# Kernel optimization log

Hardware: AMD Instinct MI355X
Metric: run time of the kernel (lower is better)

## Reference

```python
import math
import jax, jax.numpy as jnp
from jax import lax

D_MODEL = 2048
BATCH = 4
SEQ = 2048
DEPTH = 1
DEC_BATCH = 128
DEC_SEQ = 8

D_MIX = D_MODEL
SSD_WIDTH = D_MIX // 2
SSD_HEADDIM = 64
SSD_HEADS = SSD_WIDTH // SSD_HEADDIM
SSD_GROUPS = 2
SSD_STATE = 128
SSD_CHUNK = 128
CONV_K = 4
CONV_DIM = SSD_WIDTH + 2 * SSD_GROUPS * SSD_STATE
GM_WIDTH = D_MIX - SSD_WIDTH
GM_HEAD = 128
GM_HEADS = GM_WIDTH // GM_HEAD
GM_CHUNK = 128
D_FF = 4 * D_MODEL
D_IN_PROJ = SSD_WIDTH + CONV_DIM + SSD_HEADS + 2 * GM_WIDTH
ALPHA = (2.0 * DEPTH) ** 0.25
BETA = (8.0 * DEPTH) ** -0.25
LN_EPS = 1e-5


def layer_norm(x, g, b):
    xf = x.astype(jnp.float32)
    mu = jnp.mean(xf, -1, keepdims=True)
    var = jnp.mean(jnp.square(xf - mu), -1, keepdims=True)
    return ((xf - mu) * lax.rsqrt(var + LN_EPS) * g + b).astype(x.dtype)


def gated_group_rmsnorm(y, z, g):
    h = (y * jax.nn.silu(z)).astype(jnp.float32)
    shp = h.shape
    h = h.reshape(shp[:-1] + (SSD_GROUPS, shp[-1] // SSD_GROUPS))
    h = h * lax.rsqrt(jnp.mean(h * h, -1, keepdims=True) + LN_EPS)
    return (h.reshape(shp) * g).astype(y.dtype)


def causal_dwconv(xbc, buf, w, b):
    xp = jnp.concatenate([buf.astype(xbc.dtype), xbc], axis=1)
    y = lax.conv_general_dilated(xp, w[:, None, :].astype(xbc.dtype), window_strides=(1,), padding='VALID',
                                 dimension_numbers=('NWC', 'WIO', 'NWC'), feature_group_count=xbc.shape[-1])
    return jax.nn.silu(y + b), xp[:, -(CONV_K - 1):]


def ssd_scan(x, dt, A, Bm, Cm, D, s0):
    b, L, H, P = x.shape
    q = math.gcd(L, SSD_CHUNK)
    nc = L // q
    rep = H // SSD_GROUPS
    f32 = jnp.float32
    xc = x.astype(f32).reshape(b, nc, q, H, P)
    dtc = dt.astype(f32).reshape(b, nc, q, H)
    Bh = jnp.repeat(Bm.astype(f32), rep, axis=2).reshape(b, nc, q, H, -1)
    Ch = jnp.repeat(Cm.astype(f32), rep, axis=2).reshape(b, nc, q, H, -1)
    acum = jnp.cumsum(dtc * A.astype(f32), axis=2)
    seg = acum[:, :, :, None, :] - acum[:, :, None, :, :]
    causal = jnp.tril(jnp.ones((q, q), bool))[:, :, None]
    decay = jnp.exp(jnp.where(causal, seg, -jnp.inf))
    xdt = xc * dtc[..., None]
    scores = jnp.einsum('bcihn,bcjhn->bcijh', Ch, Bh) * decay
    y_diag = jnp.einsum('bcijh,bcjhp->bcihp', scores, xdt)
    decay_end = jnp.exp(acum[:, :, -1:, :] - acum)
    chunk_states = jnp.einsum('bcjhn,bcjhp->bchpn', Bh * decay_end[..., None], xdt)
    chunk_decay = jnp.exp(acum[:, :, -1, :])

    def step(s, inp):
        st, dc = inp
        return dc[:, :, None, None] * s + st, s

    s_final, s_in = lax.scan(step, s0.astype(f32),
                             (jnp.moveaxis(chunk_states, 1, 0), jnp.moveaxis(chunk_decay, 1, 0)))
    s_in = jnp.moveaxis(s_in, 0, 1)
    y_off = jnp.einsum('bcihn,bchpn->bcihp', Ch, s_in) * jnp.exp(acum)[..., None]
    y = y_diag + y_off + D.astype(f32)[:, None] * xc
    return y.reshape(b, L, H, P).astype(x.dtype), s_final.astype(s0.dtype)


def chunk_spatial_gate(u, v, ln_g, ln_b, w_s, b_s):
    b, L, _ = u.shape
    q = min(GM_CHUNK, L)
    nc = L // q
    u = jax.nn.gelu(u)
    v = layer_norm(jax.nn.gelu(v), ln_g, ln_b)
    w = jnp.where(jnp.tril(jnp.ones((q, q), bool)), w_s[:, :q, :q], 0.0)
    vc = v.reshape(b, nc, q, GM_HEADS, GM_HEAD)
    mixed = jnp.einsum('hij,bcjhd->bcihd', w, vc) + jnp.transpose(b_s[:, :q])[None, None, :, :, None]
    return u * mixed.reshape(b, L, GM_WIDTH).astype(u.dtype), v


def hybrid_mixer(h, conv_buf, ssm_state, w_in, conv_w, conv_b, dt_bias, a_log, d_skip, ssd_norm_g,
                 gm_ln_g, gm_ln_b, gm_w_s, gm_b_s, w_out):
    b, L, _ = h.shape
    proj = h @ w_in
    i1 = SSD_WIDTH
    i2 = i1 + CONV_DIM
    i3 = i2 + SSD_HEADS
    i4 = i3 + GM_WIDTH
    z, xbc, dt_raw, u, v = jnp.split(proj, [i1, i2, i3, i4], axis=-1)
    xbc, new_buf = causal_dwconv(xbc, conv_buf, conv_w, conv_b)
    xs, Bm, Cm = jnp.split(xbc, [SSD_WIDTH, SSD_WIDTH + SSD_GROUPS * SSD_STATE], axis=-1)
    dt = jax.nn.softplus((dt_raw + dt_bias).astype(jnp.float32))
    A = -jnp.exp(a_log.astype(jnp.float32))
    y, s_new = ssd_scan(xs.reshape(b, L, SSD_HEADS, SSD_HEADDIM), dt, A,
                        Bm.reshape(b, L, SSD_GROUPS, SSD_STATE), Cm.reshape(b, L, SSD_GROUPS, SSD_STATE),
                        d_skip, ssm_state)
    y_ssd = gated_group_rmsnorm(y.reshape(b, L, SSD_WIDTH), z, ssd_norm_g)
    y_gm, v_rows = chunk_spatial_gate(u, v, gm_ln_g, gm_ln_b, gm_w_s, gm_b_s)
    out = jnp.concatenate([y_ssd, y_gm], axis=-1) @ w_out
    return out, new_buf, s_new, v_rows


def decoder_layer(x, c, conv_buf, ssm_state, w_mod, b_mod, w_in, conv_w, conv_b, dt_bias, a_log, d_skip,
                  ssd_norm_g, gm_ln_g, gm_ln_b, gm_w_s, gm_b_s, w_out, ln_mix_g, ln_mix_b,
                  w_ff1, w_ff2, ln_ffn_g, ln_ffn_b):
    mod = (jax.nn.silu(c) @ w_mod + b_mod)[:, None, :]
    sh_m, sc_m, g_m, sh_f, sc_f, g_f = jnp.split(mod, 6, axis=-1)
    h = x * (1 + sc_m) + sh_m
    mix, new_buf, s_new, v_rows = hybrid_mixer(h, conv_buf, ssm_state, w_in, conv_w, conv_b, dt_bias, a_log,
                                               d_skip, ssd_norm_g, gm_ln_g, gm_ln_b, gm_w_s, gm_b_s, w_out)
    x = layer_norm(ALPHA * x + (1 + g_m) * mix, ln_mix_g, ln_mix_b)
    h = x * (1 + sc_f) + sh_f
    f = jnp.square(jax.nn.relu(h @ w_ff1)) @ w_ff2
    x = layer_norm(ALPHA * x + (1 + g_f) * f, ln_ffn_g, ln_ffn_b)
    return x, new_buf, s_new, v_rows


def setup_inputs(seed: int = 0) -> dict:
    key = jax.random.key(seed)
    ks = iter(jax.random.split(key, 40))
    f32 = jnp.float32

    def nrm(shape, s):
        return jax.random.normal(next(ks), shape, f32) * s

    dt0 = jnp.exp(jax.random.uniform(next(ks), (DEPTH, SSD_HEADS), f32, math.log(1e-3), math.log(1e-1)))
    dt_bias = dt0 + jnp.log(-jnp.expm1(-dt0))
    a_log = jnp.log(jax.random.uniform(next(ks), (DEPTH, SSD_HEADS), f32, 1.0, 16.0))
    return {
        "x_prompt": nrm((BATCH, SEQ, D_MODEL), 1.0),
        "x_sample": nrm((DEC_BATCH, DEC_SEQ, D_MODEL), 1.0),
        "state_ssm": nrm((DEPTH, DEC_BATCH, SSD_HEADS, SSD_HEADDIM, SSD_STATE), 0.5),
        "state_conv": nrm((DEPTH, DEC_BATCH, CONV_K - 1, CONV_DIM), 1.0),
        "c_prompt": nrm((BATCH, D_MODEL), 1.0),
        "c_sample": nrm((DEC_BATCH, D_MODEL), 1.0),
        "ln_in_g": 1.0 + nrm((D_MODEL,), 0.02),
        "ln_in_b": nrm((D_MODEL,), 0.02),
        "w_mod": nrm((DEPTH, D_MODEL, 6 * D_MODEL), 0.5 * D_MODEL ** -0.5),
        "b_mod": nrm((DEPTH, 6 * D_MODEL), 0.02),
        "w_in": nrm((DEPTH, D_MODEL, D_IN_PROJ), D_MODEL ** -0.5),
        "conv_w": nrm((DEPTH, CONV_K, CONV_DIM), CONV_K ** -0.5),
        "conv_b": nrm((DEPTH, CONV_DIM), 0.02),
        "dt_bias": dt_bias,
        "a_log": a_log,
        "d_skip": 1.0 + nrm((DEPTH, SSD_HEADS), 0.02),
        "ssd_norm_g": 1.0 + nrm((DEPTH, SSD_WIDTH), 0.02),
        "gm_ln_g": 1.0 + nrm((DEPTH, GM_WIDTH), 0.02),
        "gm_ln_b": nrm((DEPTH, GM_WIDTH), 0.02),
        "gm_w_s": nrm((DEPTH, GM_HEADS, GM_CHUNK, GM_CHUNK), GM_CHUNK ** -0.5),
        "gm_b_s": 1.0 + nrm((DEPTH, GM_HEADS, GM_CHUNK), 0.02),
        "w_out": nrm((DEPTH, D_MIX, D_MODEL), BETA * D_MIX ** -0.5),
        "ln_mix_g": 1.0 + nrm((DEPTH, D_MODEL), 0.02),
        "ln_mix_b": nrm((DEPTH, D_MODEL), 0.02),
        "w_ff1": nrm((DEPTH, D_MODEL, D_FF), D_MODEL ** -0.5),
        "w_ff2": nrm((DEPTH, D_FF, D_MODEL), BETA * D_FF ** -0.5),
        "ln_ffn_g": 1.0 + nrm((DEPTH, D_MODEL), 0.02),
        "ln_ffn_b": nrm((DEPTH, D_MODEL), 0.02),
    }


def reference(x_prompt, x_sample, state_ssm, state_conv, c_prompt, c_sample, ln_in_g, ln_in_b,
              w_mod, b_mod, w_in, conv_w, conv_b, dt_bias, a_log, d_skip, ssd_norm_g, gm_ln_g, gm_ln_b,
              gm_w_s, gm_b_s, w_out, ln_mix_g, ln_mix_b, w_ff1, w_ff2, ln_ffn_g, ln_ffn_b):
    bp = x_prompt.shape[0]
    xp = layer_norm(x_prompt, ln_in_g, ln_in_b)
    xs = layer_norm(x_sample, ln_in_g, ln_in_b)
    ssm_p, conv_p, ssm_s, conv_s, v_s = [], [], [], [], []
    for l in range(DEPTH):
        prm = (w_mod[l], b_mod[l], w_in[l], conv_w[l], conv_b[l], dt_bias[l], a_log[l], d_skip[l],
               ssd_norm_g[l], gm_ln_g[l], gm_ln_b[l], gm_w_s[l], gm_b_s[l], w_out[l], ln_mix_g[l], ln_mix_b[l],
               w_ff1[l], w_ff2[l], ln_ffn_g[l], ln_ffn_b[l])
        zero_buf = jnp.zeros((bp, CONV_K - 1, CONV_DIM), xp.dtype)
        zero_ssm = jnp.zeros((bp, SSD_HEADS, SSD_HEADDIM, SSD_STATE), state_ssm.dtype)
        xp, buf_p, s_p, _ = decoder_layer(xp, c_prompt, zero_buf, zero_ssm, *prm)
        xs, buf_s, s_s, v_rows = decoder_layer(xs, c_sample, state_conv[l], state_ssm[l], *prm)
        ssm_p.append(s_p)
        conv_p.append(buf_p)
        ssm_s.append(s_s)
        conv_s.append(buf_s)
        v_s.append(v_rows)
    return (xp, xs, jnp.stack(ssm_p), jnp.stack(conv_p), jnp.stack(ssm_s), jnp.stack(conv_s), jnp.stack(v_s))
```

## Files before the change

kernel.hip:

```cpp
#include <hip/hip_runtime.h>
#include <cstdio>
#include <cstdint>
namespace pg8 {
#define PG8_LAS __attribute__((address_space(3)))
typedef unsigned short bf16_t;
typedef short bf16x8 __attribute__((ext_vector_type(8)));
typedef float f32x4 __attribute__((ext_vector_type(4)));
typedef unsigned u32x4 __attribute__((ext_vector_type(4)));
constexpr int BM = 256, BK = 64, HALF = 128, HTB = HALF * BK * 2  , STAGE_BYTES = 8 * HTB, NXCD = 8, WGM = 8;

__host__ __device__ __forceinline__ int lds_byte(int r, int c) { const int st = (r >> 4) * 2 + (c >> 5), rr = r & 15, cc = c & 31, ob = rr * 64 + cc * 2; return st * 1024 + (ob ^ (((ob >> 9) & 1) << 5)); }
__host__ __device__ __forceinline__ void stage_rc(int b, int& R, int& C) { const int st = b / 1024, sb = b % 1024, swz = sb ^ (((sb >> 9) & 1) << 5); R = (st >> 1) * 16 + swz / 64; C = (st & 1) * 32 + (swz % 64) / 2; }
__host__ __device__ __forceinline__ int perm32(int rho) { const int n = rho >> 4, i = rho & 15; return 8 * (i >> 2) + 4 * n + (i & 3); }

struct Unit { int pm, pn, kt0, nkt, slab; };
struct Gemm { const bf16_t* A; const bf16_t* Bt; int M, N, K, pad; };

struct StaticOrder {
    int nM, nN, nwg, G, c, nktf;
    __host__ __device__ void init(int M, int N, int G_, int c_, int K) { nM = M / BM; nN = N / BM; nwg = nM * nN; G = G_; c = c_; nktf = K / BK; }
    __host__ __device__ bool next(int i, Unit& u) const {
        const long L = (long)i * G + c; if (L >= nwg) return false;
        int wgid = (int)L; { const int q = nwg / NXCD, r = nwg % NXCD, xcd = wgid % NXCD, off = wgid / NXCD; wgid = (xcd < r ? xcd * (q + 1) : r * (q + 1) + (xcd - r) * q) + off; }
        const int nig = WGM * nN, gid = wgid / nig, fm = gid * WGM, gsz = (nM - fm) < WGM ? (nM - fm) : WGM;
// ... 334 lines not shown
        __builtin_amdgcn_s_waitcnt(0);
        unsigned nloc = b.st[0], nx = b.st[1];
        if (nloc == 0u) { xcd_barrier_complete(bar, b.x, nloc, nx); b.st[0] = nloc; b.st[1] = nx; }
        const unsigned old = xb_add(&bar[XB_XSUB(b.x)], 1u);
        const unsigned gen = old / nloc;
        if (old + 1u == (gen + 1u) * nloc) {
            __builtin_amdgcn_fence(__ATOMIC_RELEASE, "agent");
            asm volatile("s_waitcnt vmcnt(0)" ::: "memory");
            const unsigned og = xb_add(&bar[XB_TOP], 1u);
            const unsigned tg = og / nx;
            if (og + 1u == (tg + 1u) * nx) xb_add(&bar[XB_TOPGEN], 1u);
            else XB_SPIN(xb_ld(&bar[XB_TOPGEN]) == tg, bar);
            __builtin_amdgcn_fence(__ATOMIC_ACQUIRE, "agent");
            xb_add(&bar[XB_XGEN(b.x)], 1u);
            asm volatile("s_waitcnt vmcnt(0)" ::: "memory");
        } else {
            XB_SPIN(xb_ld(&bar[XB_XGEN(b.x)]) == gen, bar);
            __builtin_amdgcn_fence(__ATOMIC_ACQUIRE, "agent");
            asm volatile("s_waitcnt vmcnt(0)" ::: "memory");
        }
    }
    __syncthreads();
}


struct Args { const float* in[28]; float* out; unsigned char* ws; };
struct VB { int vt, id, n; LAS float* scr; };

__device__ __forceinline__ float vb_sum(float v, LAS float* red, int vt) {
    v = wave_sum(v);
    __syncthreads();
    if ((vt & 63) == 0) red[vt >> 6] = v;
    __syncthreads();
    return (red[0] + red[1]) + (red[2] + red[3]);
}


typedef short bf16x8 __attribute__((ext_vector_type(8)));
typedef unsigned u32x4 __attribute__((ext_vector_type(4)));
typedef unsigned u32x2 __attribute__((ext_vector_type(2)));
constexpr int LDT = 136;
constexpr int SSD_IMG = 128 * LDT * 2;
constexpr int SSD_XT = 256 * LDT * 2;
__device__ __forceinline__ unsigned pk_bf16(float lo, float hi) { unsigned r; asm volatile("v_cvt_pk_bf16_f32 %0, %1, %2" : "=v"(r) : "v"(lo), "v"(hi)); return r; }
__device__ __forceinline__ float fast_silu(float a) { return a * __builtin_amdgcn_rcpf(1.f + __expf(-a)); }

// ... 949 lines not shown
    const int c = lane & 7;
#pragma unroll
    for (int j = 0; j < 4; ++j) { const int n = (lane >> 3) + 8 * j; const LAS float* s = scr + (8 * c) * 33 + n;
        u32x4 o; o.x = pk_bf16(s[0 * 33], s[1 * 33]); o.y = pk_bf16(s[2 * 33], s[3 * 33]); o.z = pk_bf16(s[4 * 33], s[5 * 33]); o.w = pk_bf16(s[6 * 33], s[7 * 33]);
        *(u32x4*)(WT + (size_t)(n0 + n) * K + k0 + 8 * c) = o; }
    asm volatile("s_waitcnt lgkmcnt(0)" ::: "memory");
}
constexpr int MOD_LDW = 136, MOD_WBUF = 48 * MOD_LDW * 2;
__device__ __forceinline__ void mod_item(LAS unsigned char* lds, int item, const bf16* __restrict__ csilu, const float* __restrict__ w_mod, const float* __restrict__ b_mod, float* __restrict__ mod) {
    int tid = threadIdx.x; asm volatile("" : "+v"(tid)); const int wid = __builtin_amdgcn_readfirstlane(tid >> 6), lane = tid & 63, fr = lane & 15, fq = lane >> 4;
    const int n0 = 48 * item;
    __syncthreads();
    const bool stg = tid < 384;
    const int sn4 = tid % 12, skq = tid / 12;
    const float* wsrc = w_mod + (size_t)(4 * skq) * NMOD + n0 + 4 * sn4;
    f32x4 pre[4][4];
    if (stg) {
#pragma unroll
        for (int u = 0; u < 4; ++u)
#pragma unroll
            for (int j = 0; j < 4; ++j) pre[u][j] = __builtin_nontemporal_load((const f32x4*)(wsrc + (size_t)(128 * u + j) * NMOD)); }
    constexpr int ALD = 136, ABUF = 132 * ALD * 2;
    LAS unsigned char* abase = lds + 2 * MOD_WBUF;
    u32x4 areg[5];
#define MOD_ALOAD(kcn) do { _Pragma("unroll") for (int i_ = 0; i_ < 5; ++i_) { const int p_ = tid + 512 * i_; if (p_ < 132 * 16) areg[i_] = *(const u32x4*)(csilu + (size_t)(p_ >> 4) * DM + 128 * (kcn) + 8 * (p_ & 15)); } } while (0)
    MOD_ALOAD(0);
    f32x4 acc[3], acc9[3];
#pragma unroll
    for (int nt = 0; nt < 3; ++nt) { acc[nt] = (f32x4){0.f, 0.f, 0.f, 0.f}; acc9[nt] = (f32x4){0.f, 0.f, 0.f, 0.f}; }
#pragma unroll 1
    for (int kc4 = 0; kc4 < 16; kc4 += 4) {
#pragma unroll
      for (int u = 0; u < 4; ++u) { const int kc = kc4 + u;
        LAS bf16* Wb = (LAS bf16*)(lds + (u & 1) * MOD_WBUF); LAS bf16* Ab = (LAS bf16*)(abase + (u & 1) * ABUF);
#pragma unroll
        for (int i_ = 0; i_ < 5; ++i_) { const int p_ = tid + 512 * i_; if (p_ < 132 * 16) *(LAS u32x4*)(Ab + (p_ >> 4) * ALD + 8 * (p_ & 15)) = areg[i_]; }
        if (kc < 15) MOD_ALOAD(kc + 1);
        if (stg) {
#pragma unroll
            for (int e = 0; e < 4; ++e) { u32x2 w; w.x = pk_bf16(pre[u][0][e], pre[u][1][e]); w.y = pk_bf16(pre[u][2][e], pre[u][3][e]); *(LAS u32x2*)(Wb + (4 * sn4 + e) * MOD_LDW + 4 * skq) = w; }
            if (kc < 12) {
#pragma unroll
                for (int j = 0; j < 4; ++j) pre[u][j] = __builtin_nontemporal_load((const f32x4*)(wsrc + (size_t)(128 * (kc + 4) + j) * NMOD)); }
        }
        __syncthreads();
#pragma unroll
        for (int ks = 0; ks < 4; ++ks) {
            const int kk = 32 * ks + 8 * fq;
            const bf16x8 afr = *(LAS bf16x8*)(Ab + (16 * wid + fr) * ALD + kk);
            bf16x8 bfr[3];
#pragma unroll
            for (int nt = 0; nt < 3; ++nt) bfr[nt] = *(LAS bf16x8*)(Wb + (16 * nt + fr) * MOD_LDW + kk);
#pragma unroll
            for (int nt = 0; nt < 3; ++nt) acc[nt] = __builtin_amdgcn_mfma_f32_16x16x32_bf16(afr, bfr[nt], acc[nt], 0, 0, 0);
            if (((4 * kc + ks) & 7) == wid) {
                u32x4 ep = (u32x4){0u, 0u, 0u, 0u};
                if (fr < 4) ep = *(LAS u32x4*)(Ab + (128 + fr) * ALD + kk);
                const bf16x8 ef = __builtin_bit_cast(bf16x8, ep);
#pragma unroll
                for (int nt = 0; nt < 3; ++nt) acc9[nt] = __builtin_amdgcn_mfma_f32_16x16x32_bf16(ef, bfr[nt], acc9[nt], 0, 0, 0);
// ... 25 lines not shown
                                                bf16* __restrict__ A2, float* __restrict__ out) {
    int tid = threadIdx.x; asm volatile("" : "+v"(tid)); const int wid = __builtin_amdgcn_readfirstlane(tid >> 6), lane = tid & 63, fr = lane & 15, fq = lane >> 4;
    const int bs = item >> 1, g = item & 1, R0 = MP + bs * DSEQ, h = g * 8 + wid;
    LAS float* xs = (LAS float*)(lds + SM_XS); LAS float* Bs = (LAS float*)(lds + SM_BS); LAS float* Cs = (LAS float*)(lds + SM_CS); LAS float* Gl = (LAS float*)(lds + SM_G); LAS float* sqb = (LAS float*)(lds + SM_SQ);
    __syncthreads();
#define SM_LOAD_XP_ROW(dstv, pos, chn) do { if ((pos) < 3) { const float* sp_ = state_conv + ((size_t)bs * 3 + (pos)) * CONVD + (chn); const f32x4 a_ = *(const f32x4*)sp_, b_ = *(const f32x4*)(sp_ + 4); \
            dstv[0] = a_[0]; dstv[1] = a_[1]; dstv[2] = a_[2]; dstv[3] = a_[3]; dstv[4] = b_[0]; dstv[5] = b_[1]; dstv[6] = b_[2]; dstv[7] = b_[3]; } \
        else { const u32x4 q_ = *(const u32x4*)(proj + (size_t)(R0 + (pos) - 3) * NPROJ + PX + (chn)); \
            _Pragma("unroll") for (int e_ = 0; e_ < 4; ++e_) { dstv[2 * e_] = __uint_as_float(q_[e_] << 16); dstv[2 * e_ + 1] = __uint_as_float(q_[e_] & 0xffff0000u); } } } while (0)
#define SM_CONV_TASK(chn, dstp) do { const int ch_ = (chn); float r_[4][8]; \
        _Pragma("unroll") for (int k = 0; k < 4; ++k) SM_LOAD_XP_ROW(r_[k], wid + k, ch_); \
        float o_[8]; { const f32x4 a_ = *(const f32x4*)(conv_b + ch_), b_ = *(const f32x4*)(conv_b + ch_ + 4); o_[0] = a_[0]; o_[1] = a_[1]; o_[2] = a_[2]; o_[3] = a_[3]; o_[4] = b_[0]; o_[5] = b_[1]; o_[6] = b_[2]; o_[7] = b_[3]; } \
        _Pragma("unroll") for (int k = 0; k < 4; ++k) { const f32x4 a_ = *(const f32x4*)(conv_w + k * CONVD + ch_), b_ = *(const f32x4*)(conv_w + k * CONVD + ch_ + 4); \
            o_[0] += a_[0] * r_[k][0]; o_[1] += a_[1] * r_[k][1]; o_[2] += a_[2] * r_[k][2]; o_[3] += a_[3] * r_[k][3]; o_[4] += b_[0] * r_[k][4]; o_[5] += b_[1] * r_[k][5]; o_[6] += b_[2] * r_[k][6]; o_[7] += b_[3] * r_[k][7]; } \
        LAS float* d_ = (dstp); *(LAS f32x4*)d_ = (f32x4){fast_silu(o_[0]), fast_silu(o_[1]), fast_silu(o_[2]), fast_silu(o_[3])}; *(LAS f32x4*)(d_ + 4) = (f32x4){fast_silu(o_[4]), fast_silu(o_[5]), fast_silu(o_[6]), fast_silu(o_[7])}; \
        if (wid >= 5) { float* c_ = out + O_CONVS + ((size_t)bs * 3 + (wid - 5)) * CONVD + ch_; *(f32x4*)c_ = (f32x4){r_[3][0], r_[3][1], r_[3][2], r_[3][3]}; *(f32x4*)(c_ + 4) = (f32x4){r_[3][4], r_[3][5], r_[3][6], r_[3][7]}; } } while (0)
    SM_CONV_TASK(g * 512 + 8 * lane, xs + wid * 512 + 8 * lane);
    { const int cg = lane & 31;
      SM_CONV_TASK(cg < 16 ? SSDW + g * NSTATE + 8 * cg : SSDW + NGRP * NSTATE + g * NSTATE + 8 * (cg - 16), (cg < 16 ? Bs + 8 * cg : Cs + 8 * (cg - 16)) + wid * 128); }
#undef SM_CONV_TASK
#undef SM_LOAD_XP_ROW
    const float* sp = state_ssm + ((size_t)(bs * NHEAD + h) * HDIM) * NSTATE;
    f32x4 S[4][4][2];
#pragma unroll
    for (int mt = 0; mt < 4; ++mt)
#pragma unroll
        for (int ks = 0; ks < 4; ++ks) { const float* q = sp + (size_t)(16 * mt + fr) * NSTATE + 32 * ks + 8 * fq; S[mt][ks][0] = __builtin_nontemporal_load((const f32x4*)q); S[mt][ks][1] = __builtin_nontemporal_load((const f32x4*)(q + 4)); }
    const float A = -__expf(a_log[h]), Dh = d_skip[h];
    float dtv[8], ac[8];
    { float run = 0.f;
#pragma unroll
      for (int t = 0; t < 8; ++t) { dtv[t] = dt[(size_t)(R0 + t) * 16 + h]; run += dtv[t] * A; ac[t] = run; } }
    __syncthreads();
    if (tid < 64) { const int t = tid >> 3, s = tid & 7; float a = 0.f;
        for (int n = 0; n < NSTATE; n += 4) { const f32x4 cv = *(LAS f32x4*)(Cs + t * 128 + n), bv = *(LAS f32x4*)(Bs + s * 128 + n); a += (cv[0] * bv[0] + cv[1] * bv[1]) + (cv[2] * bv[2] + cv[3] * bv[3]); }
        Gl[t * 8 + s] = a; }
    __syncthreads();
    f32x4 yacc[4];
#pragma unroll
    for (int mt = 0; mt < 4; ++mt) yacc[mt] = (f32x4){0.f, 0.f, 0.f, 0.f};
    float act_ = 0.f;
#pragma unroll
    for (int t = 0; t < 8; ++t) act_ = fr == t ? ac[t] : act_;
    const float et = __expf(act_);
#pragma unroll
    for (int ks = 0; ks < 4; ++ks) {
        u32x4 cp = (u32x4){0u, 0u, 0u, 0u};
        if (fr < 8) { const f32x4 c0 = *(LAS f32x4*)(Cs + fr * 128 + 32 * ks + 8 * fq), c1 = *(LAS f32x4*)(Cs + fr * 128 + 32 * ks + 8 * fq + 4);
            cp.x = pk_bf16(c0[0] * et, c0[1] * et); cp.y = pk_bf16(c0[2] * et, c0[3] * et); cp.z = pk_bf16(c1[0] * et, c1[1] * et); cp.w = pk_bf16(c1[2] * et, c1[3] * et); }
        const bf16x8 cf = __builtin_bit_cast(bf16x8, cp);
// ... 9 lines not shown
            gp.x = pk_bf16(gd[0], gd[1]); gp.y = pk_bf16(gd[2], gd[3]); gp.z = pk_bf16(gd[4], gd[5]); gp.w = pk_bf16(gd[6], gd[7]); }
        const bf16x8 gf = __builtin_bit_cast(bf16x8, gp);
#pragma unroll
        for (int mt = 0; mt < 4; ++mt) { u32x4 xp = (u32x4){0u, 0u, 0u, 0u};
            if (fq == 0) { const LAS float* xq = xs + wid * 64 + 16 * mt + fr;
                xp.x = pk_bf16(xq[0], xq[512]); xp.y = pk_bf16(xq[1024], xq[1536]); xp.z = pk_bf16(xq[2048], xq[2560]); xp.w = pk_bf16(xq[3072], xq[3584]); }
            yacc[mt] = __builtin_amdgcn_mfma_f32_16x16x32_bf16(__builtin_bit_cast(bf16x8, xp), gf, yacc[mt], 0, 0, 0); }
    }
    { const float dc = __expf(ac[7]);
#pragma unroll
      for (int mt = 0; mt < 4; ++mt)
#pragma unroll
          for (int ks = 0; ks < 4; ++ks) { S[mt][ks][0] = S[mt][ks][0] * dc; S[mt][ks][1] = S[mt][ks][1] * dc; }
#pragma unroll
      for (int t = 0; t < 8; ++t) { const float wt = dtv[t] * __expf(ac[7] - ac[t]);
          float xw[4];
#pragma unroll
          for (int mt = 0; mt < 4; ++mt) xw[mt] = wt * xs[t * 512 + wid * 64 + 16 * mt + fr];
#pragma unroll
          for (int ks = 0; ks < 4; ++ks) { const f32x4 b0 = *(LAS f32x4*)(Bs + t * 128 + 32 * ks + 8 * fq), b1 = *(LAS f32x4*)(Bs + t * 128 + 32 * ks + 8 * fq + 4);
#pragma unroll
              for (int mt = 0; mt < 4; ++mt) { S[mt][ks][0] = S[mt][ks][0] + b0 * xw[mt]; S[mt][ks][1] = S[mt][ks][1] + b1 * xw[mt]; } } }
      float* so = out + O_SSMS + ((size_t)(bs * NHEAD + h) * HDIM) * NSTATE;
#pragma unroll
      for (int mt = 0; mt < 4; ++mt)
#pragma unroll
          for (int ks = 0; ks < 4; ++ks) { float* q = so + (size_t)(16 * mt + fr) * NSTATE + 32 * ks + 8 * fq; __builtin_nontemporal_store(S[mt][ks][0], (f32x4*)q); __builtin_nontemporal_store(S[mt][ks][1], (f32x4*)(q + 4)); } }
    float hq[4][4]; float sq = 0.f;
    if (fr < 8) {
#pragma unroll
        for (int mt = 0; mt < 4; ++mt) { const int p0 = 16 * mt + 4 * fq;
            const u32x2 zr = *(const u32x2*)(proj + (size_t)(R0 + fr) * NPROJ + PZ + h * HDIM + p0);
            const float z[4] = {__uint_as_float(zr.x << 16), __uint_as_float(zr.x & 0xffff0000u), __uint_as_float(zr.y << 16), __uint_as_float(zr.y & 0xffff0000u)};
            const f32x4 xv = *(LAS f32x4*)(xs + fr * 512 + wid * 64 + p0);
#pragma unroll
            for (int r = 0; r < 4; ++r) { hq[mt][r] = (yacc[mt][r] + Dh * xv[r]) * fast_silu(z[r]); sq += hq[mt][r] * hq[mt][r]; } }
    }
    sq += __shfl_xor(sq, 16); sq += __shfl_xor(sq, 32);
    if (lane < 8) sqb[lane * 8 + wid] = sq;
    __syncthreads();
    if (fr < 8) { const f32x4 s0 = *(LAS f32x4*)(sqb + fr * 8), s1 = *(LAS f32x4*)(sqb + fr * 8 + 4);
        const float rs = 1.f / sqrtf(((s0[0] + s0[1]) + (s0[2] + s0[3]) + (s1[0] + s1[1]) + (s1[2] + s1[3])) * (1.f / 512.f) + LN_EPS);
#pragma unroll
        for (int mt = 0; mt < 4; ++mt) { const int ch = h * HDIM + 16 * mt + 4 * fq; const f32x4 gv = *(const f32x4*)(gw + ch);
            u32x2 o; o.x = pk_bf16(hq[mt][0] * rs * gv[0], hq[mt][1] * rs * gv[1]); o.y = pk_bf16(hq[mt][2] * rs * gv[2], hq[mt][3] * rs * gv[3]);
            *(u32x2*)(A2 + (size_t)(R0 + fr) * DM + ch) = o; } }
}

__device__ __forceinline__ void p_transpose_tile(const VB& v, bool on, const float* __restrict__ W, int K, int ld, int col0, int N, bf16* __restrict__ WT, int item) {
    LAS float* tile = v.scr;
// ... 211 lines not shown
      asm volatile("s_waitcnt vmcnt(0)" ::: "memory");
      __syncthreads();
      if (t_ == 0) { __builtin_amdgcn_fence(__ATOMIC_RELEASE, "agent"); asm volatile("s_waitcnt vmcnt(0)" ::: "memory"); (void)xb_add(ctlw + CW_CSILU, 1u); }
      LAS float* scr = (LAS float*)(lds + wv * 8448);
      constexpr int I1 = 32 * 80, I2 = 32 * 64, I3 = 32 * 64, I4 = 32 * 256, I5 = 128 * 64;
      const int IT = (G == 256) ? I1 + I2 : I1 + I2 + I3 + I4 + I5;
      for (int it = gw; it < IT; it += NGW) { int r = it;
          if (r < I1) { p0_transpose_item(w_in, DM, DINP, 80, Wt_in, scr, r, lane); continue; } r -= I1;
          if (r < I2) { p0_transpose_item(w_in + 2576, DM, DINP, 64, Wt_in + (size_t)2560 * DM, scr, r, lane); continue; } r -= I2;
          if (r < I3) { p0_transpose_item(w_out, DM, DM, 64, Wt_out, scr, r, lane); continue; } r -= I3;
          if (r < I4) { p0_transpose_item(w_ff1, DM, DFF, 256, Wt_ff1, scr, r, lane); continue; } r -= I4;
          p0_transpose_item(w_ff2, DFF, DM, 64, Wt_ff2, scr, r, lane); }
      for (int i = (int)blockIdx.x * 512 + t_; i < 256 * DM; i += G * 512) { const int h = i / DM, k = i % DM; Wt_in[(size_t)(NPROJ + h) * DM + k] = h < 16 ? f2bf(w_in[(size_t)k * DINP + 2560 + h]) : (bf16)0; }
    }
    { int t_ = threadIdx.x; asm volatile("" : "+v"(t_));
      if (t_ == 0) { unsigned* tmo = ctlw + CW_BAR; XB_SPIN(xb_ld(ctlw + CW_CSILU) < (unsigned)G, tmo); __builtin_amdgcn_fence(__ATOMIC_ACQUIRE, "agent"); asm volatile("s_waitcnt vmcnt(0)" ::: "memory"); }
      __syncthreads(); }
    if (G == 256) mod_item(lds, ((int)blockIdx.x & 7) * 32 + ((int)blockIdx.x >> 3), csilu, w_mod, b_mod, mod);
    else for (int it = blockIdx.x; it < NMOD / 48; it += G) mod_item(lds, it, csilu, w_mod, b_mod, mod);
    xcd_barrier(bar);
    { int t_ = threadIdx.x; asm volatile("" : "+v"(t_)); const int lane = t_ & 63, gw = (int)blockIdx.x * NWAVES + __builtin_amdgcn_readfirstlane(t_ >> 6), NGW = G * NWAVES;
      LAS float* UV = (LAS float*)lds;
      __syncthreads();
      for (int i = t_; i < NPB * DM; i += NWAVES * 64) { const int bb = i / DM, c = i % DM; const float* mr = mod + (size_t)bb * NMOD; const float sc1 = 1.f + mr[DM + c];
          UV[bb * 2 * DM + c] = ln_in_g[c] * sc1; UV[bb * 2 * DM + DM + c] = ln_in_b[c] * sc1 + mr[c]; }
      __syncthreads();
      const int rs_odd = gw & 1, rs_j = gw >> 1, rs_n = (G == 256) ? (rs_odd ? 5 : 4) : (MROWS - gw + NGW - 1) / NGW;
#pragma unroll 1
      for (int rs_k = 0; rs_k < rs_n; ++rs_k) { const int r = (G != 256) ? gw + rs_k * NGW : rs_odd ? 3072 + rs_j + 1024 * rs_k : (rs_k == 0 ? MP + rs_j : rs_j + 1024 * (rs_k - 1));
          if (r < MP) w_ln_h1_lds(r, lane, x_prompt + (size_t)r * DM, UV + (r >> 11) * 2 * DM, stats, hbuf);
          else w_ln_h1_row(r, lane, x_prompt, x_sample, ln_in_g, ln_in_b, mod, stats, hbuf, nullptr); } }
    xcd_barrier(bar);
    { pg8::Gemm g{hbuf, Wt_in, MROWS, NPROJ + 256, DM, 0}; pg8::StaticOrder S; S.init(MROWS, NPROJ + 256, G, (int)blockIdx.x, DM); pg8::EpiProj E{proj, dt, dt_bias};
      pg8::gemm_phase<pg8::EpiProj, pg8::StaticOrder, true, true>(lds, g, S, E); }
    if (G == 256 && blockIdx.x >= 172) {
        int t_ = threadIdx.x; asm volatile("" : "+v"(t_)); const int lane = t_ & 63, wv = __builtin_amdgcn_readfirstlane(t_ >> 6); LAS float* scr = (LAS float*)(lds + wv * 8448);
        for (int it = ((int)blockIdx.x - 172) * NWAVES + wv; it < 32 * 256 + 32 * 64; it += 84 * NWAVES) {
            if (it < 32 * 256) p0_transpose_item(w_ff1, DM, DFF, 256, Wt_ff1, scr, it, lane); else p0_transpose_item(w_out, DM, DM, 64, Wt_out, scr, it - 32 * 256, lane); } }
    xcd_barrier(bar);
    { const bool sample_first = (((int)blockIdx.x >> 3) & 1) != 0;
#pragma unroll 1
      for (int step = 0; step < 3; ++step) {
        const int what = (step == 1) ? 0 : (((step == 0) == sample_first) ? 1 : 2);
        if (what == 0) {
    { MAKE_VB();
    for (int i = vb.id * 256 + vb.vt; i < NPB * 3 * CONVD; i += vb.n * 256) { const int bb = i / (3 * CONVD), jj = (i / CONVD) % 3, cc = i % CONVD; out[O_CONVP + i] = bf2f(proj[(size_t)(bb * SEQ + SEQ - 3 + jj) * NPROJ + PX + cc]); }
    }
    { int t_ = threadIdx.x; asm volatile("" : "+v"(t_)); const int lane = t_ & 63, gw = (int)blockIdx.x * NWAVES + __builtin_amdgcn_readfirstlane(t_ >> 6), NGW = G * NWAVES;
// ... 17 lines not shown
            u32x4 w; w.x = pk_bf16(sv[0], sv[1]); w.y = pk_bf16(sv[2], sv[3]); w.z = pk_bf16(sv[4], sv[5]); w.w = pk_bf16(sv[6], sv[7]);
            *(u32x4*)(s_in + ((size_t)((bb * 16 + cc) * 16 + hh) * (HDIM * NSTATE / 8) + rem) * 8) = w;
#pragma unroll
            for (int k = 0; k < 4; ++k) { sv[2 * k] = sv[2 * k] * dc[cc] + __uint_as_float(cv[cc][k] << 16); sv[2 * k + 1] = sv[2 * k + 1] * dc[cc] + __uint_as_float(cv[cc][k] & 0xffff0000u); } }
        *(f32x4*)(out + O_SSMP + (size_t)e * 8) = (f32x4){sv[0], sv[1], sv[2], sv[3]}; *(f32x4*)(out + O_SSMP + (size_t)e * 8 + 4) = (f32x4){sv[4], sv[5], sv[6], sv[7]}; }
    }
    xcd_barrier(bar);
    { MAKE_VB();
    }
    if (G == 256) {
        const int bx = (int)blockIdx.x, rh = (bx >> 3) & 1, w = (bx & 7) + 8 * (bx >> 4);
        ssd_phaseC_half(lds, 2 * w + rh, proj, dt, conv_w, conv_b, a_log, d_skip, ssd_norm_g, s_in, xsb, hbuf);
        if (rh == 0) gmlp_group(lds, w & 7, w >> 3, 16, 3, proj, gm_w_s, gm_b_s, hbuf);
        else { gmlp_group(lds, w & 7, 48 + (w >> 3), 0, 1, proj, gm_w_s, gm_b_s, hbuf); gmlp_sample_item(w, proj, out + O_CV, gm_w_s, gm_b_s, hbuf); }
    } else {
        for (int it = blockIdx.x; it < NPB * 16 * NGRP * 2; it += G) ssd_phaseC_half(lds, it, proj, dt, conv_w, conv_b, a_log, d_skip, ssd_norm_g, s_in, xsb, hbuf);
        for (int it = blockIdx.x; it < NPB * 16 * GMNH; it += G) gmlp_group(lds, it & 7, it >> 3, 0, 1, proj, gm_w_s, gm_b_s, hbuf);
        for (int bs = blockIdx.x; bs < NSB; bs += G) gmlp_sample_item(bs, proj, out + O_CV, gm_w_s, gm_b_s, hbuf);
    }
    xcd_barrier(bar);
    { pg8::Gemm g{hbuf, Wt_out, MROWS, DM, DM, 0}; pg8::EpiBf16S E{mixb, slab1, DM, 0};
      if (G == 256) { pg8::SplitOrder S; S.init((int)blockIdx.x, DM); pg8::gemm_phase<pg8::EpiBf16S, pg8::SplitOrder, true, true>(lds, g, S, E); }
      else { pg8::StaticOrder S; S.init(MROWS, DM, G, (int)blockIdx.x, DM); pg8::gemm_phase<pg8::EpiBf16S, pg8::StaticOrder, true, true>(lds, g, S, E); } }
    xcd_barrier(bar);
    { int t_ = threadIdx.x; asm volatile("" : "+v"(t_)); const int lane = t_ & 63, gw = (int)blockIdx.x * NWAVES + __builtin_amdgcn_readfirstlane(t_ >> 6), NGW = G * NWAVES;
      LAS float* Cc = (LAS float*)lds; LAS float* Bt = Cc + 4 * DM;
      __syncthreads();
      for (int c = t_; c < DM; c += NWAVES * 64) { Cc[c] = ALPHA * ln_in_g[c]; Cc[DM + c] = ALPHA * ln_in_b[c]; Cc[2 * DM + c] = ln_mix_g[c]; Cc[3 * DM + c] = ln_mix_b[c]; }
      for (int i = t_; i < NPB * DM; i += NWAVES * 64) { const int bb = i / DM, c = i % DM; const float* mr = mod + (size_t)bb * NMOD; const float sc1 = 1.f + mr[4 * DM + c];
          Bt[bb * 3 * DM + c] = 1.f + mr[2 * DM + c]; Bt[bb * 3 * DM + DM + c] = ln_mix_g[c] * sc1; Bt[bb * 3 * DM + 2 * DM + c] = ln_mix_b[c] * sc1 + mr[3 * DM + c]; }
      __syncthreads();
      const int rs_odd = gw & 1, rs_j = gw >> 1, rs_n = (G == 256) ? (rs_odd ? 5 : 4) : (MROWS - gw + NGW - 1) / NGW;
#pragma unroll 1
      for (int rs_k = 0; rs_k < rs_n; ++rs_k) { const int r = (G != 256) ? gw + rs_k * NGW : rs_odd ? 3072 + rs_j + 1024 * rs_k : (rs_k == 0 ? MP + rs_j : rs_j + 1024 * (rs_k - 1));
          if (r < MP) w_ln_mix3_lds(r, lane, x_prompt + (size_t)r * DM, mixb + (size_t)r * DM, stats, Cc, Bt + (r >> 11) * 3 * DM, (bf16*)(out + O_YP) + (size_t)r * 2 * DM, hbuf + (size_t)r * DM);
          else w_ln_mix3_row(r, lane, x_prompt, x_sample, stats, ln_in_g, ln_in_b, mod, mixb, G == 256 ? slab1 : nullptr, ln_mix_g, ln_mix_b, (bf16*)(out + O_YP), 2 * DM, hbuf); } }
    xcd_barrier(bar);
    { pg8::Gemm g{hbuf, Wt_ff1, MROWS, DFF, DM, 0}; pg8::StaticOrder S; S.init(MROWS, DFF, G, (int)blockIdx.x, DM); pg8::EpiBf16P<2> E{hid, DFF, 0};
      pg8::gemm_phase<pg8::EpiBf16P<2>, pg8::StaticOrder, true, true>(lds, g, S, E); }
    if (G == 256 && blockIdx.x >= 128) {
        int t_ = threadIdx.x; asm volatile("" : "+v"(t_)); const int lane = t_ & 63, wv = __builtin_amdgcn_readfirstlane(t_ >> 6); LAS float* scr = (LAS float*)(lds + wv * 8448);
        for (int it = ((int)blockIdx.x - 128) * NWAVES + wv; it < 128 * 64; it += 128 * NWAVES) p0_transpose_item(w_ff2, DFF, DM, 64, Wt_ff2, scr, it, lane); }
    xcd_barrier(bar);
    { pg8::Gemm g{hid, Wt_ff2, MROWS, DM, DFF, 0}; pg8::EpiBf16S E{mixb, slab2, DM, 0};
      if (G == 256) { pg8::SplitOrder S; S.init((int)blockIdx.x, DFF); pg8::gemm_phase<pg8::EpiBf16S, pg8::SplitOrder, true, true>(lds, g, S, E); }
      else { pg8::StaticOrder S; S.init(MROWS, DM, G, (int)blockIdx.x, DFF); pg8::gemm_phase<pg8::EpiBf16S, pg8::StaticOrder, true, true>(lds, g, S, E); } }
    xcd_barrier(bar);
    { int t_ = threadIdx.x; asm volatile("" : "+v"(t_)); const int lane = t_ & 63, gw = (int)blockIdx.x * NWAVES + __builtin_amdgcn_readfirstlane(t_ >> 6), NGW = G * NWAVES;
      LAS float* Cc = (LAS float*)lds; LAS float* GF = Cc + 2 * DM;
      __syncthreads();
      for (int c = t_; c < DM; c += NWAVES * 64) { Cc[c] = ln_ffn_g[c]; Cc[DM + c] = ln_ffn_b[c]; }
      for (int i = t_; i < NPB * DM; i += NWAVES * 64) { const int bb = i / DM, c = i % DM; GF[i] = 1.f + mod[(size_t)bb * NMOD + 5 * DM + c]; }
      __syncthreads();
      const int rs_odd = gw & 1, rs_j = gw >> 1, rs_n = (G == 256) ? (rs_odd ? 5 : 4) : (MROWS - gw + NGW - 1) / NGW;
#pragma unroll 1
      for (int rs_k = 0; rs_k < rs_n; ++rs_k) { const int r = (G != 256) ? gw + rs_k * NGW : rs_odd ? 3072 + rs_j + 1024 * rs_k : (rs_k == 0 ? MP + rs_j : rs_j + 1024 * (rs_k - 1));
          if (r < MP) w_ln_out3_lds(r, lane, (const bf16*)(out + O_YP) + (size_t)r * 2 * DM, mixb + (size_t)r * DM, Cc, GF + (r >> 11) * DM, out + O_YP + (size_t)r * DM, GF + NPB * DM + (gw & 7) * DM);
          else w_ln_out3_row(r, lane, mod, (const bf16*)(out + O_YP), 2 * DM, mixb, G == 256 ? slab2 : nullptr, ln_ffn_g, ln_ffn_b, out + O_YP); } }
}

extern "C" void kernel_launch(void* const* d_in, const int* in_sizes, int n_in, void* d_out, int out_size, void* d_ws, size_t ws_size, hipStream_t stream) {
    static int grid = 0;
    if (grid == 0) {
        if (n_in != 28 || ws_size < WS_END) { fprintf(stderr, "kernel_launch: unexpected n_in %d / ws_size %zu\n", n_in, ws_size); grid = -1; return; }
        int dev = 0, cus = 0;
        if (hipGetDevice(&dev) != hipSuccess || hipDeviceGetAttribute(&cus, hipDeviceAttributeMultiprocessorCount, dev) != hipSuccess) { grid = -1; return; }
        if (hipFuncSetAttribute((const void*)mega_fwd, hipFuncAttributeMaxDynamicSharedMemorySize, LDS_BYTES) != hipSuccess) { fprintf(stderr, "kernel_launch: hipFuncSetAttribute failed\n"); grid = -1; return; }
        int per_cu = 0; (void)hipOccupancyMaxActiveBlocksPerMultiprocessor(&per_cu, (const void*)mega_fwd, NWAVES * 64, LDS_BYTES); (void)hipGetLastError();
        if (per_cu < 1) fprintf(stderr, "kernel_launch: occupancy query reports %d blocks per CU\n", per_cu);
        grid = cus;
    }
    if (grid < 0) return;
    (void)hipMemsetAsync((char*)d_ws + WS_CTL, 0, CTL_ZERO_BYTES, stream);
    Args a{};
    for (int i = 0; i < 28; ++i) a.in[i] = (const float*)d_in[i];
    a.out = (float*)d_out; a.ws = (unsigned char*)d_ws;
// ... 3 lines not shown
```

Baseline: 981.6 us.

## Overlap LN constant staging with grid barriers and coalesce SSM state I/O

Adds a barrier variant in which the non-leader waves fill LDS with LayerNorm and modulation constants while thread 0 spins on the cross-XCD barrier. This hides the per-phase constant setup that previously ran after the barrier. It also vectorises the ln_in constant setup, deepens the conditioning-input register prefetch in the modulation GEMM to four chunks, and routes the SSM state load and store through an LDS transpose so global accesses are contiguous. The costs are more registers, extra LDS traffic, and reliance on the fill not touching LDS still in use by the preceding GEMM.

```diff
diff --git a/kernel.hip b/kernel.hip
--- a/kernel.hip
+++ b/kernel.hip
@@ -380,6 +380,34 @@
     }
     __syncthreads();
 }
+template <class F> __device__ __forceinline__ void xcd_barrier_fill(const XcdBarrier& b, F&& fill) {
+    asm volatile("s_waitcnt vmcnt(0)" ::: "memory");
+    __syncthreads();
+    if (threadIdx.x == 0) {
+        unsigned* bar = b.bar;
+        __builtin_amdgcn_s_waitcnt(0);
+        unsigned nloc = b.st[0], nx = b.st[1];
+        if (nloc == 0u) { xcd_barrier_complete(bar, b.x, nloc, nx); b.st[0] = nloc; b.st[1] = nx; }
+        const unsigned old = xb_add(&bar[XB_XSUB(b.x)], 1u);
+        const unsigned gen = old / nloc;
+        if (old + 1u == (gen + 1u) * nloc) {
+            __builtin_amdgcn_fence(__ATOMIC_RELEASE, "agent");
+            asm volatile("s_waitcnt vmcnt(0)" ::: "memory");
+            const unsigned og = xb_add(&bar[XB_TOP], 1u);
+            const unsigned tg = og / nx;
+            if (og + 1u == (tg + 1u) * nx) xb_add(&bar[XB_TOPGEN], 1u);
+            else XB_SPIN(xb_ld(&bar[XB_TOPGEN]) == tg, bar);
+            __builtin_amdgcn_fence(__ATOMIC_ACQUIRE, "agent");
+            xb_add(&bar[XB_XGEN(b.x)], 1u);
+            asm volatile("s_waitcnt vmcnt(0)" ::: "memory");
+        } else {
+            XB_SPIN(xb_ld(&bar[XB_XGEN(b.x)]) == gen, bar);
+            __builtin_amdgcn_fence(__ATOMIC_ACQUIRE, "agent");
+            asm volatile("s_waitcnt vmcnt(0)" ::: "memory");
+        }
+    } else if (threadIdx.x >= 64) { fill(); }
+    __syncthreads();
+}
 
 
 struct Args { const float* in[28]; float* out; unsigned char* ws; };
@@ -1375,9 +1403,10 @@
             for (int j = 0; j < 4; ++j) pre[u][j] = __builtin_nontemporal_load((const f32x4*)(wsrc + (size_t)(128 * u + j) * NMOD)); }
     constexpr int ALD = 136, ABUF = 132 * ALD * 2;
     LAS unsigned char* abase = lds + 2 * MOD_WBUF;
-    u32x4 areg[5];
-#define MOD_ALOAD(kcn) do { _Pragma("unroll") for (int i_ = 0; i_ < 5; ++i_) { const int p_ = tid + 512 * i_; if (p_ < 132 * 16) areg[i_] = *(const u32x4*)(csilu + (size_t)(p_ >> 4) * DM + 128 * (kcn) + 8 * (p_ & 15)); } } while (0)
-    MOD_ALOAD(0);
+    u32x4 areg[4][5];
+#define MOD_ALOAD(u_, kcn) do { _Pragma("unroll") for (int i_ = 0; i_ < 5; ++i_) { const int p_ = tid + 512 * i_; if (p_ < 132 * 16) areg[u_][i_] = *(const u32x4*)(csilu + (size_t)(p_ >> 4) * DM + 128 * (kcn) + 8 * (p_ & 15)); } } while (0)
+#pragma unroll
+    for (int u = 0; u < 4; ++u) MOD_ALOAD(u, u);
     f32x4 acc[3], acc9[3];
 #pragma unroll
     for (int nt = 0; nt < 3; ++nt) { acc[nt] = (f32x4){0.f, 0.f, 0.f, 0.f}; acc9[nt] = (f32x4){0.f, 0.f, 0.f, 0.f}; }
@@ -1387,8 +1416,8 @@
       for (int u = 0; u < 4; ++u) { const int kc = kc4 + u;
         LAS bf16* Wb = (LAS bf16*)(lds + (u & 1) * MOD_WBUF); LAS bf16* Ab = (LAS bf16*)(abase + (u & 1) * ABUF);
 #pragma unroll
-        for (int i_ = 0; i_ < 5; ++i_) { const int p_ = tid + 512 * i_; if (p_ < 132 * 16) *(LAS u32x4*)(Ab + (p_ >> 4) * ALD + 8 * (p_ & 15)) = areg[i_]; }
-        if (kc < 15) MOD_ALOAD(kc + 1);
+        for (int i_ = 0; i_ < 5; ++i_) { const int p_ = tid + 512 * i_; if (p_ < 132 * 16) *(LAS u32x4*)(Ab + (p_ >> 4) * ALD + 8 * (p_ & 15)) = areg[u][i_]; }
+        if (kc < 12) MOD_ALOAD(u, kc + 4);
         if (stg) {
 #pragma unroll
             for (int e = 0; e < 4; ++e) { u32x2 w; w.x = pk_bf16(pre[u][0][e], pre[u][1][e]); w.y = pk_bf16(pre[u][2][e], pre[u][3][e]); *(LAS u32x2*)(Wb + (4 * sn4 + e) * MOD_LDW + 4 * skq) = w; }
@@ -1460,10 +1489,18 @@
 #undef SM_LOAD_XP_ROW
     const float* sp = state_ssm + ((size_t)(bs * NHEAD + h) * HDIM) * NSTATE;
     f32x4 S[4][4][2];
+    LAS float* tw = (LAS float*)(lds + SM_END) + wid * (16 * 132);
 #pragma unroll
     for (int mt = 0; mt < 4; ++mt)
 #pragma unroll
-        for (int ks = 0; ks < 4; ++ks) { const float* q = sp + (size_t)(16 * mt + fr) * NSTATE + 32 * ks + 8 * fq; S[mt][ks][0] = __builtin_nontemporal_load((const f32x4*)q); S[mt][ks][1] = __builtin_nontemporal_load((const f32x4*)(q + 4)); }
+        for (int i = 0; i < 8; ++i) S[mt][i >> 1][i & 1] = __builtin_nontemporal_load((const f32x4*)(sp + (size_t)(16 * mt) * NSTATE + 256 * i + 4 * lane));
+#pragma unroll
+    for (int mt = 0; mt < 4; ++mt) {
+#pragma unroll
+        for (int i = 0; i < 8; ++i) *(LAS f32x4*)(tw + (2 * i + (lane >> 5)) * 132 + 4 * (lane & 31)) = S[mt][i >> 1][i & 1];
+#pragma unroll
+        for (int ks = 0; ks < 4; ++ks) { S[mt][ks][0] = *(LAS f32x4*)(tw + fr * 132 + 32 * ks + 8 * fq); S[mt][ks][1] = *(LAS f32x4*)(tw + fr * 132 + 32 * ks + 8 * fq + 4); }
+    }
     const float A = -__expf(a_log[h]), Dh = d_skip[h];
     float dtv[8], ac[8];
     { float run = 0.f;
@@ -1519,10 +1556,14 @@
 #pragma unroll
               for (int mt = 0; mt < 4; ++mt) { S[mt][ks][0] = S[mt][ks][0] + b0 * xw[mt]; S[mt][ks][1] = S[mt][ks][1] + b1 * xw[mt]; } } }
       float* so = out + O_SSMS + ((size_t)(bs * NHEAD + h) * HDIM) * NSTATE;
-#pragma unroll
-      for (int mt = 0; mt < 4; ++mt)
-#pragma unroll
-          for (int ks = 0; ks < 4; ++ks) { float* q = so + (size_t)(16 * mt + fr) * NSTATE + 32 * ks + 8 * fq; __builtin_nontemporal_store(S[mt][ks][0], (f32x4*)q); __builtin_nontemporal_store(S[mt][ks][1], (f32x4*)(q + 4)); } }
+      LAS float* tw = (LAS float*)(lds + SM_END) + wid * (16 * 132);
+#pragma unroll
+      for (int mt = 0; mt < 4; ++mt) {
+#pragma unroll
+          for (int ks = 0; ks < 4; ++ks) { *(LAS f32x4*)(tw + fr * 132 + 32 * ks + 8 * fq) = S[mt][ks][0]; *(LAS f32x4*)(tw + fr * 132 + 32 * ks + 8 * fq + 4) = S[mt][ks][1]; }
+#pragma unroll
+          for (int i = 0; i < 8; ++i) { const f32x4 t = *(LAS f32x4*)(tw + (2 * i + (lane >> 5)) * 132 + 4 * (lane & 31)); __builtin_nontemporal_store(t, (f32x4*)(so + (size_t)(16 * mt) * NSTATE + 256 * i + 4 * lane)); }
+      } }
     float hq[4][4]; float sq = 0.f;
     if (fr < 8) {
 #pragma unroll
@@ -1780,8 +1821,13 @@
     { int t_ = threadIdx.x; asm volatile("" : "+v"(t_)); const int lane = t_ & 63, gw = (int)blockIdx.x * NWAVES + __builtin_amdgcn_readfirstlane(t_ >> 6), NGW = G * NWAVES;
       LAS float* UV = (LAS float*)lds;
       __syncthreads();
-      for (int i = t_; i < NPB * DM; i += NWAVES * 64) { const int bb = i / DM, c = i % DM; const float* mr = mod + (size_t)bb * NMOD; const float sc1 = 1.f + mr[DM + c];
-          UV[bb * 2 * DM + c] = ln_in_g[c] * sc1; UV[bb * 2 * DM + DM + c] = ln_in_b[c] * sc1 + mr[c]; }
+      {
+          const int c = 4 * t_; const f32x4 g = *(const f32x4*)(ln_in_g + c), b = *(const f32x4*)(ln_in_b + c);
+          f32x4 sc[NPB], sh[NPB];
+#pragma unroll
+          for (int bb = 0; bb < NPB; ++bb) { sc[bb] = *(const f32x4*)(mod + (size_t)bb * NMOD + DM + c); sh[bb] = *(const f32x4*)(mod + (size_t)bb * NMOD + c); }
+#pragma unroll
+          for (int bb = 0; bb < NPB; ++bb) { const f32x4 s1 = sc[bb] + 1.f; *(LAS f32x4*)(UV + bb * 2 * DM + c) = g * s1; *(LAS f32x4*)(UV + bb * 2 * DM + DM + c) = b * s1 + sh[bb]; } }
       __syncthreads();
       const int rs_odd = gw & 1, rs_j = gw >> 1, rs_n = (G == 256) ? (rs_odd ? 5 : 4) : (MROWS - gw + NGW - 1) / NGW;
 #pragma unroll 1
@@ -1845,14 +1891,20 @@
     { pg8::Gemm g{hbuf, Wt_out, MROWS, DM, DM, 0}; pg8::EpiBf16S E{mixb, slab1, DM, 0};
       if (G == 256) { pg8::SplitOrder S; S.init((int)blockIdx.x, DM); pg8::gemm_phase<pg8::EpiBf16S, pg8::SplitOrder, true, true>(lds, g, S, E); }
       else { pg8::StaticOrder S; S.init(MROWS, DM, G, (int)blockIdx.x, DM); pg8::gemm_phase<pg8::EpiBf16S, pg8::StaticOrder, true, true>(lds, g, S, E); } }
-    xcd_barrier(bar);
+    {
+      LAS float* Cc = (LAS float*)lds; LAS float* Bt = Cc + 4 * DM;
+      xcd_barrier_fill(bar, [&]() { int t_ = threadIdx.x; asm volatile("" : "+v"(t_));
+#pragma unroll 1
+        for (int cg = t_ - 64; cg < 512; cg += 448) {
+          const int c = 4 * cg; const f32x4 g1 = *(const f32x4*)(ln_in_g + c), b1 = *(const f32x4*)(ln_in_b + c), g2 = *(const f32x4*)(ln_mix_g + c), b2 = *(const f32x4*)(ln_mix_b + c);
+          f32x4 gm[NPB], scf[NPB], shf[NPB];
+#pragma unroll
+          for (int bb = 0; bb < NPB; ++bb) { const float* mr = mod + (size_t)bb * NMOD + c; gm[bb] = *(const f32x4*)(mr + 2 * DM); shf[bb] = *(const f32x4*)(mr + 3 * DM); scf[bb] = *(const f32x4*)(mr + 4 * DM); }
+          *(LAS f32x4*)(Cc + c) = g1 * ALPHA; *(LAS f32x4*)(Cc + DM + c) = b1 * ALPHA; *(LAS f32x4*)(Cc + 2 * DM + c) = g2; *(LAS f32x4*)(Cc + 3 * DM + c) = b2;
+#pragma unroll
+          for (int bb = 0; bb < NPB; ++bb) { const f32x4 s1 = scf[bb] + 1.f; *(LAS f32x4*)(Bt + bb * 3 * DM + c) = gm[bb] + 1.f; *(LAS f32x4*)(Bt + bb * 3 * DM + DM + c) = g2 * s1; *(LAS f32x4*)(Bt + bb * 3 * DM + 2 * DM + c) = b2 * s1 + shf[bb]; } } }); }
     { int t_ = threadIdx.x; asm volatile("" : "+v"(t_)); const int lane = t_ & 63, gw = (int)blockIdx.x * NWAVES + __builtin_amdgcn_readfirstlane(t_ >> 6), NGW = G * NWAVES;
       LAS float* Cc = (LAS float*)lds; LAS float* Bt = Cc + 4 * DM;
-      __syncthreads();
-      for (int c = t_; c < DM; c += NWAVES * 64) { Cc[c] = ALPHA * ln_in_g[c]; Cc[DM + c] = ALPHA * ln_in_b[c]; Cc[2 * DM + c] = ln_mix_g[c]; Cc[3 * DM + c] = ln_mix_b[c]; }
-      for (int i = t_; i < NPB * DM; i += NWAVES * 64) { const int bb = i / DM, c = i % DM; const float* mr = mod + (size_t)bb * NMOD; const float sc1 = 1.f + mr[4 * DM + c];
-          Bt[bb * 3 * DM + c] = 1.f + mr[2 * DM + c]; Bt[bb * 3 * DM + DM + c] = ln_mix_g[c] * sc1; Bt[bb * 3 * DM + 2 * DM + c] = ln_mix_b[c] * sc1 + mr[3 * DM + c]; }
-      __syncthreads();
       const int rs_odd = gw & 1, rs_j = gw >> 1, rs_n = (G == 256) ? (rs_odd ? 5 : 4) : (MROWS - gw + NGW - 1) / NGW;
 #pragma unroll 1
       for (int rs_k = 0; rs_k < rs_n; ++rs_k) { const int r = (G != 256) ? gw + rs_k * NGW : rs_odd ? 3072 + rs_j + 1024 * rs_k : (rs_k == 0 ? MP + rs_j : rs_j + 1024 * (rs_k - 1));
@@ -1868,13 +1920,20 @@
     { pg8::Gemm g{hid, Wt_ff2, MROWS, DM, DFF, 0}; pg8::EpiBf16S E{mixb, slab2, DM, 0};
       if (G == 256) { pg8::SplitOrder S; S.init((int)blockIdx.x, DFF); pg8::gemm_phase<pg8::EpiBf16S, pg8::SplitOrder, true, true>(lds, g, S, E); }
       else { pg8::StaticOrder S; S.init(MROWS, DM, G, (int)blockIdx.x, DFF); pg8::gemm_phase<pg8::EpiBf16S, pg8::StaticOrder, true, true>(lds, g, S, E); } }
-    xcd_barrier(bar);
+    {
+      LAS float* Cc = (LAS float*)lds; LAS float* GF = Cc + 2 * DM;
+      xcd_barrier_fill(bar, [&]() { int t_ = threadIdx.x; asm volatile("" : "+v"(t_));
+#pragma unroll 1
+        for (int cg = t_ - 64; cg < 512; cg += 448) {
+          const int c = 4 * cg; const f32x4 g3 = *(const f32x4*)(ln_ffn_g + c), b3 = *(const f32x4*)(ln_ffn_b + c);
+          f32x4 gf[NPB];
+#pragma unroll
+          for (int bb = 0; bb < NPB; ++bb) gf[bb] = *(const f32x4*)(mod + (size_t)bb * NMOD + 5 * DM + c);
+          *(LAS f32x4*)(Cc + c) = g3; *(LAS f32x4*)(Cc + DM + c) = b3;
+#pragma unroll
+          for (int bb = 0; bb < NPB; ++bb) *(LAS f32x4*)(GF + bb * DM + c) = gf[bb] + 1.f; } }); }
     { int t_ = threadIdx.x; asm volatile("" : "+v"(t_)); const int lane = t_ & 63, gw = (int)blockIdx.x * NWAVES + __builtin_amdgcn_readfirstlane(t_ >> 6), NGW = G * NWAVES;
       LAS float* Cc = (LAS float*)lds; LAS float* GF = Cc + 2 * DM;
-      __syncthreads();
-      for (int c = t_; c < DM; c += NWAVES * 64) { Cc[c] = ln_ffn_g[c]; Cc[DM + c] = ln_ffn_b[c]; }
-      for (int i = t_; i < NPB * DM; i += NWAVES * 64) { const int bb = i / DM, c = i % DM; GF[i] = 1.f + mod[(size_t)bb * NMOD + 5 * DM + c]; }
-      __syncthreads();
       const int rs_odd = gw & 1, rs_j = gw >> 1, rs_n = (G == 256) ? (rs_odd ? 5 : 4) : (MROWS - gw + NGW - 1) / NGW;
 #pragma unroll 1
       for (int rs_k = 0; rs_k < rs_n; ++rs_k) { const int r = (G != 256) ? gw + rs_k * NGW : rs_odd ? 3072 + rs_j + 1024 * rs_k : (rs_k == 0 ? MP + rs_j : rs_j + 1024 * (rs_k - 1));
```

After: 954.4 us. -2.8%, faster.
